# Optimization experiments

Hardware: AMD Instinct MI355X
Metric: run time of the kernel (lower is better)

## Reference

```python
import math
import jax, jax.numpy as jnp
from jax import lax

D_MODEL = 2048
BATCH = 1
SEQ = 16384
DEPTH = 4
DEC_BATCH = 8
DEC_SEQ = 64
PAST_LEN = 2048

CHUNK = 64
N_MIXERS = 3
ROPE_THETA = 10000.0
EPS = 1e-6

A_HD = 64
A_VD = 2 * A_HD
A_HEADS = D_MODEL // A_VD
A_W = A_HEADS * A_VD
Q_BLOCK = 128

R_DK = 256
R_HEADS = D_MODEL // R_DK
R_DV = 2 * R_DK
R_QK = R_HEADS * R_DK
R_V = R_HEADS * R_DV

M_CHUNK = 128
M_GROUPS = 8
M_W = 2 * D_MODEL
M_GD = M_W // M_GROUPS

N_A = (DEPTH + 2) // 3
N_B = (DEPTH + 1) // 3
N_C = DEPTH // 3


def rms_norm(x, w):
    xf = x.astype(jnp.float32)
    y = xf * lax.rsqrt(jnp.mean(xf * xf, axis=-1, keepdims=True) + EPS)
    return (y * w.astype(jnp.float32)).astype(x.dtype)


def rms_norm_plain(x):
    xf = x.astype(jnp.float32)
    return xf * lax.rsqrt(jnp.mean(xf * xf, axis=-1, keepdims=True) + EPS)


def split_heads(x, heads):
    return x.reshape(x.shape[:-1] + (heads, x.shape[-1] // heads))


def rope(x, pos):
    d = x.shape[-1]
    inv = ROPE_THETA ** (-jnp.arange(0, d, 2, dtype=jnp.float32) / d)
    ang = pos.astype(jnp.float32)[:, None] * inv[None, :]
    cos = jnp.cos(ang)[None, :, None, :]
    sin = jnp.sin(ang)[None, :, None, :]
    xf = x.astype(jnp.float32)
    x1, x2 = xf[..., : d // 2], xf[..., d // 2:]
    return jnp.concatenate([x1 * cos - x2 * sin, x2 * cos + x1 * sin], axis=-1).astype(x.dtype)


def diff_lambda(lq1, lk1, lq2, lk2, lam_init):
    f = lambda a: a.astype(jnp.float32)
    return jnp.exp(jnp.sum(f(lq1) * f(lk1))) - jnp.exp(jnp.sum(f(lq2) * f(lk2))) + lam_init


def diff_project(h, pos, w_in, q_gain, k_gain):
    z = h @ w_in
    q, k, v, g = jnp.split(z, 4, axis=-1)
    q = rope(rms_norm(split_heads(q, 2 * A_HEADS), q_gain), pos)
    k = rope(rms_norm(split_heads(k, 2 * A_HEADS), k_gain), pos)
    v = split_heads(v, A_HEADS)
    return q, k, v, g


def diff_attend(q, k, v, q_pos, k_pos, lam):
    b, t = q.shape[:2]
    s_len = k.shape[1]
    sc = jnp.einsum('bthd,bshd->bhts', q.astype(jnp.float32), k.astype(jnp.float32)) * (A_HD ** -0.5)
    visible = k_pos[None, :] < ((q_pos // CHUNK + 1) * CHUNK)[:, None]
    sc = jnp.where(visible[None, None], sc, -jnp.inf)
    p = jax.nn.softmax(sc, axis=-1).reshape(b, A_HEADS, 2, t, s_len)
    a = p[:, :, 0] - lam * p[:, :, 1]
    return jnp.einsum('bhts,bshe->bthe', a, v.astype(jnp.float32))


def diff_output(o, g, sub_gain, lam_init, w_out):
    o = rms_norm(o, sub_gain) * (1.0 - lam_init)
    o = o.reshape(o.shape[:2] + (A_W,)).astype(g.dtype) * jax.nn.silu(g)
    return o @ w_out


def diff_attn_prompt(h, pos, w_in, w_out, q_gain, k_gain, lam, lam_init, sub_gain):
    q, k, v, g = diff_project(h, pos, w_in, q_gain, k_gain)
    b, s = h.shape[:2]
    nb = s // Q_BLOCK
    qb = jnp.moveaxis(q.reshape(b, nb, Q_BLOCK, 2 * A_HEADS, A_HD), 1, 0)
    pb = pos.reshape(nb, Q_BLOCK)
    o = lax.map(lambda blk: diff_attend(blk[0], k, v, blk[1], pos, lam), (qb, pb))
    o = jnp.moveaxis(o, 0, 1).reshape(b, s, A_HEADS, A_VD)
    return diff_output(o, g, sub_gain, lam_init, w_out), k, v


def diff_attn_sample(h, pos, k_past, v_past, w_in, w_out, q_gain, k_gain, lam, lam_init, sub_gain):
    q, k, v, g = diff_project(h, pos, w_in, q_gain, k_gain)
    k_all = jnp.concatenate([k_past.astype(k.dtype), k], axis=1)
    v_all = jnp.concatenate([v_past.astype(v.dtype), v], axis=1)
    k_pos = jnp.arange(k_all.shape[1], dtype=jnp.int32)
    o = diff_attend(q, k_all, v_all, pos, k_pos, lam)
    return diff_output(o, g, sub_gain, lam_init, w_out), k, v


def ret_log_gamma():
    return jnp.log1p(-(2.0 ** (-5.0 - jnp.arange(R_HEADS, dtype=jnp.float32))))


def ret_project(h, pos, w_in):
    z = h @ w_in
    q, k, v, g = jnp.split(z, [R_QK, 2 * R_QK, 2 * R_QK + R_V], axis=-1)
    q = rope(split_heads(q, R_HEADS), pos)
    k = rope(split_heads(k, R_HEADS), pos) * (R_DK ** -0.5)
    v = split_heads(v, R_HEADS)
    return q, k, v, g


def retention_chunk(state, q, k, v):
    L = q.shape[1]
    lg = ret_log_gamma()
    idx = jnp.arange(L, dtype=jnp.float32)
    diff = idx[:, None] - idx[None, :]
    decay = jnp.where(diff >= 0, jnp.exp(lg[:, None, None] * jnp.maximum(diff, 0.0)), 0.0)
    qf, kf, vf = q.astype(jnp.float32), k.astype(jnp.float32), v.astype(jnp.float32)
    inner = jnp.einsum('bihd,bjhd->bhij', qf, kf) * decay[None]
    o = jnp.einsum('bhij,bjhe->bihe', inner, vf)
    cross_decay = jnp.exp(lg[None, :] * (idx[:, None] + 1.0))
    o = o + jnp.einsum('bihd,bhde->bihe', qf, state) * cross_decay[None, :, :, None]
    k_decay = jnp.exp(lg[:, None] * (L - 1.0 - idx[None, :]))
    new_state = state * jnp.exp(lg * L)[None, :, None, None] + jnp.einsum('bjhd,bjhe,hj->bhde', kf, vf, k_decay)
    return new_state, o


def ret_output(o, g, w_out):
    o = rms_norm_plain(o)
    o = o.reshape(o.shape[:2] + (R_V,)).astype(g.dtype) * jax.nn.silu(g)
    return o @ w_out


def retention_prompt(h, pos, w_in, w_out):
    q, k, v, g = ret_project(h, pos, w_in)
    b, s = h.shape[:2]
    nc = s // CHUNK
    to_chunks = lambda a: jnp.moveaxis(a.reshape((b, nc, CHUNK) + a.shape[2:]), 1, 0)
    s0 = jnp.zeros((b, R_HEADS, R_DK, R_DV), jnp.float32)
    s_fin, o = lax.scan(lambda st, xs: retention_chunk(st, xs[0], xs[1], xs[2]), s0,
                        (to_chunks(q), to_chunks(k), to_chunks(v)))
    o = jnp.moveaxis(o, 0, 1).reshape(b, s, R_HEADS, R_DV)
    return ret_output(o, g, w_out), s_fin


def retention_sample(h, pos, state, w_in, w_out):
    q, k, v, g = ret_project(h, pos, w_in)
    s_new, o = retention_chunk(state.astype(jnp.float32), q, k, v)
    return ret_output(o, g, w_out), s_new


def cmlp_branch(h, w_in, w_out, v_gain, w_s, b_s, chunk_len):
    z = h @ w_in
    u, v, g = jnp.split(z, 3, axis=-1)
    v = rms_norm(jax.nn.gelu(v), v_gain)
    b, s = h.shape[:2]
    nc = s // chunk_len
    vc = v.reshape(b, nc, chunk_len, M_GROUPS, M_GD)
    w = jnp.tril(w_s[:, :chunk_len, :chunk_len])
    mix = jnp.einsum('gij,bcjgd->bcigd', w, vc) + b_s[:, :chunk_len].T[None, None, :, :, None]
    y = jax.nn.gelu(u) * mix.reshape(b, s, M_W).astype(u.dtype) * jax.nn.silu(g)
    return y @ w_out, v


def setup_inputs(seed: int = 0) -> dict:
    key = jax.random.key(seed)
    ks = jax.random.split(key, 24)
    nrm = lambda k, shape, scale: jax.random.normal(k, shape, jnp.float32) * scale
    gain = lambda k, shape: 1.0 + 0.01 * jax.random.normal(k, shape, jnp.float32)
    return {
        "x_prompt": nrm(ks[0], (BATCH, SEQ, D_MODEL), 1.0),
        "x_sample": nrm(ks[1], (DEC_BATCH, DEC_SEQ, D_MODEL), 1.0),
        "cache_k_attn": nrm(ks[2], (N_A, DEC_BATCH, PAST_LEN, 2 * A_HEADS, A_HD), 1.0),
        "cache_v_attn": nrm(ks[3], (N_A, DEC_BATCH, PAST_LEN, A_HEADS, A_VD), 1.0),
        "state_ret": nrm(ks[4], (N_B, DEC_BATCH, R_HEADS, R_DK, R_DV), 0.1),
        "norm_w": gain(ks[5], (DEPTH, D_MODEL)),
        "a_w_in": nrm(ks[6], (N_A, D_MODEL, 4 * A_W), D_MODEL ** -0.5),
        "a_w_out": nrm(ks[7], (N_A, A_W, D_MODEL), A_W ** -0.5),
        "a_q_gain": gain(ks[8], (N_A, A_HD)),
        "a_k_gain": gain(ks[9], (N_A, A_HD)),
        "a_lam_q1": nrm(ks[10], (N_A, A_HD), 0.1),
        "a_lam_k1": nrm(ks[11], (N_A, A_HD), 0.1),
        "a_lam_q2": nrm(ks[12], (N_A, A_HD), 0.1),
        "a_lam_k2": nrm(ks[13], (N_A, A_HD), 0.1),
        "a_sub_gain": gain(ks[14], (N_A, A_VD)),
        "r_w_in": nrm(ks[15], (N_B, D_MODEL, 2 * R_QK + 2 * R_V), D_MODEL ** -0.5),
        "r_w_out": nrm(ks[16], (N_B, R_V, D_MODEL), R_V ** -0.5),
        "c_w_in": nrm(ks[17], (N_C, D_MODEL, 3 * M_W), D_MODEL ** -0.5),
        "c_w_out": nrm(ks[18], (N_C, M_W, D_MODEL), M_W ** -0.5),
        "c_v_gain": gain(ks[19], (N_C, M_W)),
        "c_w_s": nrm(ks[20], (N_C, M_GROUPS, M_CHUNK, M_CHUNK), M_CHUNK ** -0.5),
        "c_b_s": 1.0 + nrm(ks[21], (N_C, M_GROUPS, M_CHUNK), 0.1),
    }


def reference(x_prompt, x_sample, cache_k_attn, cache_v_attn, state_ret, norm_w,
              a_w_in, a_w_out, a_q_gain, a_k_gain, a_lam_q1, a_lam_k1, a_lam_q2, a_lam_k2, a_sub_gain,
              r_w_in, r_w_out, c_w_in, c_w_out, c_v_gain, c_w_s, c_b_s):
    hp, hs = x_prompt, x_sample
    s_len = x_prompt.shape[1]
    dec_len = x_sample.shape[1]
    past = cache_k_attn.shape[2]
    pos_p = jnp.arange(s_len, dtype=jnp.int32)
    pos_s = past + jnp.arange(dec_len, dtype=jnp.int32)

    kp_l, vp_l, ks_l, vs_l = [], [], [], []
    sp_l, ss_l, vm_l = [], [], []
    for i in range(DEPTH):
        kind = i % N_MIXERS
        j = i // N_MIXERS
        np_in = rms_norm(hp, norm_w[i])
        ns_in = rms_norm(hs, norm_w[i])
        if kind == 0:
            lam_init = 0.8 - 0.6 * math.exp(-0.3 * i)
            lam = diff_lambda(a_lam_q1[j], a_lam_k1[j], a_lam_q2[j], a_lam_k2[j], lam_init)
            yp, kp, vp = diff_attn_prompt(np_in, pos_p, a_w_in[j], a_w_out[j], a_q_gain[j], a_k_gain[j],
                                          lam, lam_init, a_sub_gain[j])
            ys, kn, vn = diff_attn_sample(ns_in, pos_s, cache_k_attn[j], cache_v_attn[j], a_w_in[j], a_w_out[j],
                                          a_q_gain[j], a_k_gain[j], lam, lam_init, a_sub_gain[j])
            kp_l.append(kp); vp_l.append(vp); ks_l.append(kn); vs_l.append(vn)
        elif kind == 1:
            yp, st_p = retention_prompt(np_in, pos_p, r_w_in[j], r_w_out[j])
            ys, st_s = retention_sample(ns_in, pos_s, state_ret[j], r_w_in[j], r_w_out[j])
            sp_l.append(st_p); ss_l.append(st_s)
        else:
            yp, _ = cmlp_branch(np_in, c_w_in[j], c_w_out[j], c_v_gain[j], c_w_s[j], c_b_s[j], M_CHUNK)
            ys, v_s = cmlp_branch(ns_in, c_w_in[j], c_w_out[j], c_v_gain[j], c_w_s[j], c_b_s[j], dec_len)
            vm_l.append(v_s)
        hp = hp + yp.astype(hp.dtype)
        hs = hs + ys.astype(hs.dtype)

    return (hp, hs, jnp.stack(kp_l), jnp.stack(vp_l), jnp.stack(ks_l), jnp.stack(vs_l),
            jnp.stack(sp_l), jnp.stack(ss_l), jnp.stack(vm_l))
```

## Files before the change

### kernel.hip

```cpp
#include <hip/hip_runtime.h>
#include <cstdio>
#include <cstdint>

__device__ __forceinline__ int lane_now() { int l; asm volatile("v_mbcnt_lo_u32_b32 %0, -1, 0\n\tv_mbcnt_hi_u32_b32 %0, -1, %0" : "=v"(l)); return l; }
namespace pg8 {
#define PG8_LAS __attribute__((address_space(3)))
typedef unsigned short bf16_t;
typedef short bf16x8 __attribute__((ext_vector_type(8)));
typedef float f32x4 __attribute__((ext_vector_type(4)));
typedef unsigned u32x4 __attribute__((ext_vector_type(4)));
constexpr int BM = 256, BK = 64, HALF = 128, HTB = HALF * BK * 2, STAGE_BYTES = 8 * HTB, NXCD = 8, WGM = 8;

__host__ __device__ __forceinline__ int lds_byte(int r, int c) { const int st = (r >> 4) * 2 + (c >> 5), rr = r & 15, cc = c & 31, ob = rr * 64 + cc * 2; return st * 1024 + (ob ^ (((ob >> 9) & 1) << 5)); }
__host__ __device__ __forceinline__ void stage_rc(int b, int& R, int& C) { const int st = b / 1024, sb = b % 1024, swz = sb ^ (((sb >> 9) & 1) << 5); R = (st >> 1) * 16 + swz / 64; C = (st & 1) * 32 + (swz % 64) / 2; }
__host__ __device__ __forceinline__ int perm32(int rho) { const int n = rho >> 4, i = rho & 15; return 8 * (i >> 2) + 4 * n + (i & 3); }

struct Unit { int pm, pn; const char* a; const char* b; };
struct GemmP { int lda, ldb, nt; };

struct StaticOrder {
    int nM, nN, nwg, G, c; const char* A; const char* B; size_t ta, tb;
    __host__ __device__ void init(int nM_, int nN_, int G_, int c_, const void* A_, const void* B_, int lda, int ldb) { nM = nM_; nN = nN_; nwg = nM * nN; G = G_; c = c_; A = (const char*)A_; B = (const char*)B_; ta = (size_t)BM * lda * 2; tb = (size_t)BM * ldb * 2; }
    __host__ __device__ bool next(int i, Unit& u) const {
        const long L = (long)i * G + c; if (L >= nwg) return false;
// ... 35 lines not shown
            for (int m = 0; m < 4; ++m) { const int r = u.pm * BM + ai * HALF + wr * 64 + m * 16 + fr; const float* bp = (r < split) ? base_p + (size_t)r * 2048 : base_s + (size_t)(r - split) * 2048;
#pragma unroll
                for (int bj = 0; bj < 2; ++bj)
#pragma unroll
                    for (int n = 0; n < 2; ++n) bs[m][bj][n] = *(const f32x4*)(bp + col0 + bj * HALF + n * 16); }
#pragma unroll
            for (int m = 0; m < 4; ++m) { const int r = u.pm * BM + ai * HALF + wr * 64 + m * 16 + fr; float* op = out + (size_t)r * 2048;
#pragma unroll
                for (int bj = 0; bj < 2; ++bj)
#pragma unroll
                    for (int n = 0; n < 2; ++n) *(f32x4*)(op + col0 + bj * HALF + n * 16) = bs[m][bj][n] + acc[ai][bj][m][n]; }
            asm volatile("" ::: "memory");
        }
    }
};

template <int MODE> struct EpiResidB {
    static constexpr int BMODE = 1;
    const float* base_p; const float* base_s; bf16_t* HB; float* out; float* SSQ2;
    __device__ __forceinline__ void operator()(const f32x4 (&acc)[2][2][4][2], const Unit& u, int wr, int wc, int fr, int fq) const {
        { const int l_ = lane_now(); fr = l_ & 15; fq = l_ >> 4; }
        const int col0 = u.pn * BM + wc * 32 + 8 * fq;
#pragma unroll
        for (int ai = 0; ai < 2; ++ai) {
            f32x4 b0[4][2], b1[4][2]; u32x4 hb[4][2];
#pragma unroll
            for (int m = 0; m < 4; ++m) { const int r = u.pm * BM + ai * HALF + wr * 64 + m * 16 + fr;
#pragma unroll
                for (int bj = 0; bj < 2; ++bj) {
                    if (MODE == 0) { const float* bp = ((r < 16384) ? base_p + (size_t)r * 2048 : base_s + (size_t)(r - 16384) * 2048) + col0 + bj * HALF; b0[m][bj] = *(const f32x4*)bp; b1[m][bj] = *(const f32x4*)(bp + 4); }
                    else hb[m][bj] = *(const u32x4*)(HB + (size_t)r * 2048 + col0 + bj * HALF); } }
#pragma unroll
            for (int m = 0; m < 4; ++m) { const int r = u.pm * BM + ai * HALF + wr * 64 + m * 16 + fr; float ss = 0.f;
#pragma unroll
                for (int bj = 0; bj < 2; ++bj) { f32x4 h0, h1;
                    if (MODE == 0) { h0 = b0[m][bj] + acc[ai][bj][m][0]; h1 = b1[m][bj] + acc[ai][bj][m][1]; }
                    else { const u32x4 w = hb[m][bj];
                        h0 = (f32x4){__builtin_bit_cast(float, w.x << 16), __builtin_bit_cast(float, w.x & 0xffff0000u), __builtin_bit_cast(float, w.y << 16), __builtin_bit_cast(float, w.y & 0xffff0000u)} + acc[ai][bj][m][0];
                        h1 = (f32x4){__builtin_bit_cast(float, w.z << 16), __builtin_bit_cast(float, w.z & 0xffff0000u), __builtin_bit_cast(float, w.w << 16), __builtin_bit_cast(float, w.w & 0xffff0000u)} + acc[ai][bj][m][1]; }
                    if (MODE == 2) { float* op = out + (size_t)r * 2048 + col0 + bj * HALF; *(f32x4*)op = h0; *(f32x4*)(op + 4) = h1; }
                    else { u32x4 w; w.x = cvt_pk_bf16(h0[0], h0[1]); w.y = cvt_pk_bf16(h0[2], h0[3]); w.z = cvt_pk_bf16(h1[0], h1[1]); w.w = cvt_pk_bf16(h1[2], h1[3]);
                        *(u32x4*)(HB + (size_t)r * 2048 + col0 + bj * HALF) = w;
                        ss += (h0[0] * h0[0] + h0[1] * h0[1]) + (h0[2] * h0[2] + h0[3] * h0[3]) + (h1[0] * h1[0] + h1[1] * h1[1]) + (h1[2] * h1[2] + h1[3] * h1[3]); } }
                if (MODE != 2) { ss += __shfl_xor(ss, 16); ss += __shfl_xor(ss, 32); if (fq == 0) SSQ2[(size_t)r * 32 + u.pn * 4 + wc] = ss; } }
            asm volatile("" ::: "memory");
        }
    }
};

template <class Epi, class Sched, bool ALIGN_EPI = true>
__device__ __forceinline__ void gemm_phase(PG8_LAS unsigned char* lds, const GemmP g, const Sched& S, const Epi& E, int tid) {
    asm volatile("" : "+v"(tid));
    const int wid = __builtin_amdgcn_readfirstlane(tid >> 6), lane = tid & 63, wr = wid >> 2, wc = wid & 3, fr = lane & 15, fq = lane >> 4;
    const int nt = g.nt;
    unsigned voffA[2], voffB[2];
#pragma unroll
    for (int i = 0; i < 2; ++i) { int R, C; stage_rc(tid * 16 + i * 8192, R, C); const int Rb = Epi::BMODE == 2 ? (64 * (R >> 5) + perm32(R & 31)) : Epi::BMODE == 1 ? ((R & ~31) + perm32(R & 31)) : R;
        voffA[i] = (unsigned)(R * g.lda + C) * 2u; voffB[i] = (unsigned)(Rb * g.ldb + C) * 2u; }
    const size_t kstep = (size_t)(BK * 2);
    const size_t hstepA = (size_t)HALF * g.lda * 2, hstepB = (size_t)(Epi::BMODE == 2 ? 32 : HALF) * g.ldb * 2;
    const unsigned ldsw = (unsigned)wid * 1024u;
    const int aoff = lds_byte(wr * 64 + fr, fq * 8), boff = lds_byte(wc * 32 + fr, fq * 8);
#define PG8_SA(b, h) (((b) * 2 + (h)) * HTB)
#define PG8_SB(b, h) ((4 + (b) * 2 + (h)) * HTB)
#define PG8_STAGE(bufoff, gbase, voff) do { _Pragma("unroll") for (int _i = 0; _i < 2; ++_i) \
        __builtin_amdgcn_global_load_lds((const unsigned*)((const char*)(gbase) + (voff)[_i]), (PG8_LAS unsigned*)(lds + (bufoff) + ldsw + _i * 8192), 16, 0, 0); } while (0)
#define PG8_LDA(dst, b, h) do { _Pragma("unroll") for (int m = 0; m < 4; ++m) _Pragma("unroll") for (int k = 0; k < 2; ++k) dst[m][k] = *(const PG8_LAS bf16x8*)(lds + PG8_SA(b, h) + aoff + m * 2048 + k * 1024); } while (0)
#define PG8_LDB(dst, b, h) do { _Pragma("unroll") for (int n = 0; n < 2; ++n) _Pragma("unroll") for (int k = 0; k < 2; ++k) dst[n][k] = *(const PG8_LAS bf16x8*)(lds + PG8_SB(b, h) + boff + n * 2048 + k * 1024); } while (0)
#define PG8_MMA(ai, bj, At, Bt) do { __builtin_amdgcn_s_setprio(1); _Pragma("unroll") for (int m = 0; m < 4; ++m) _Pragma("unroll") for (int n = 0; n < 2; ++n) _Pragma("unroll") for (int k = 0; k < 2; ++k) \
        acc[ai][bj][m][n] = __builtin_amdgcn_mfma_f32_16x16x32_bf16(Bt[n][k], At[m][k], acc[ai][bj][m][n], 0, 0, 0); __builtin_amdgcn_s_setprio(0); } while (0)
#define PG8_WAIT_V(n) asm volatile("s_waitcnt vmcnt(" #n ")" ::: "memory")
#define PG8_WAIT_L(n) asm volatile("s_waitcnt lgkmcnt(" #n ")" ::: "memory")
#define PG8_BAR __builtin_amdgcn_s_barrier()
#define PG8_SCHED __builtin_amdgcn_sched_barrier(0)
    Unit cur, nxt; int ui = 0;
    if (!S.next(0, cur)) return;
    f32x4 acc[2][2][4][2];
#pragma unroll
    for (int a = 0; a < 2; ++a)
#pragma unroll
        for (int b = 0; b < 2; ++b)
#pragma unroll
            for (int m = 0; m < 4; ++m)
#pragma unroll
                for (int n = 0; n < 2; ++n) acc[a][b][m][n] = (f32x4){0.f, 0.f, 0.f, 0.f};
    bf16x8 At[4][2], B0[2][2], B1[2][2];
    const char* cA = cur.a; const char* cB = cur.b;
    S.a_ready(cur);
    PG8_STAGE(PG8_SB(0, 0), cB, voffB); PG8_STAGE(PG8_SB(0, 1), cB + hstepB, voffB); PG8_STAGE(PG8_SA(0, 0), cA, voffA); PG8_STAGE(PG8_SA(0, 1), cA + hstepA, voffA);
    if (wr == 1) PG8_BAR;
    PG8_WAIT_V(2); PG8_BAR;
    PG8_STAGE(PG8_SB(1, 0), cB + kstep, voffB); PG8_STAGE(PG8_SA(1, 0), cA + kstep, voffA); PG8_STAGE(PG8_SB(1, 1), cB + hstepB + kstep, voffB);
    PG8_WAIT_V(6); PG8_BAR;
    for (;;) {
        const bool has_next = S.next(ui + 1, nxt);
        const char* nA = has_next ? nxt.a : cA; const char* nB = has_next ? nxt.b : cB;
        for (int t = 0; t < nt; t += 2) {
            const bool last = (t == nt - 2);
            const char* a1 = cA + (size_t)(t + 1) * kstep;
            const char* a2 = last ? nA : cA + (size_t)(t + 2) * kstep; const char* b2 = last ? nB : cB + (size_t)(t + 2) * kstep;
            const char* a3 = a2 + kstep; const char* b3 = b2 + kstep;
            if (last && has_next) S.a_ready(nxt);
            PG8_LDB(B0, 0, 0); PG8_LDB(B1, 0, 1); PG8_SCHED; PG8_LDA(At, 0, 0); PG8_STAGE(PG8_SA(1, 1), a1 + hstepA, voffA);
            PG8_WAIT_V(8); PG8_WAIT_L(0); PG8_BAR; PG8_MMA(0, 0, At, B0); PG8_MMA(0, 1, At, B1); PG8_BAR; PG8_SCHED;
            PG8_LDA(At, 0, 1); PG8_STAGE(PG8_SB(0, 0), b2, voffB); PG8_STAGE(PG8_SB(0, 1), b2 + hstepB, voffB); PG8_STAGE(PG8_SA(0, 0), a2, voffA);
            PG8_WAIT_V(8); PG8_WAIT_L(0); PG8_BAR; PG8_MMA(1, 0, At, B0); PG8_MMA(1, 1, At, B1); PG8_BAR; PG8_SCHED;
            PG8_LDB(B0, 1, 0); PG8_LDB(B1, 1, 1); PG8_SCHED; PG8_LDA(At, 1, 0); PG8_STAGE(PG8_SA(0, 1), a2 + hstepA, voffA);
// ... 15 lines not shown
        cur = nxt; cA = nA; cB = nB; ++ui;
        if constexpr (ALIGN_EPI) { if (wr == 1) PG8_BAR; }
    }
    PG8_WAIT_V(0);
    if constexpr (!ALIGN_EPI) { if (wr == 0) PG8_BAR; }
    PG8_BAR;
#undef PG8_SA
#undef PG8_SB
#undef PG8_STAGE
#undef PG8_LDA
#undef PG8_LDB
#undef PG8_MMA
#undef PG8_WAIT_V
#undef PG8_WAIT_L
#undef PG8_BAR
#undef PG8_SCHED
}
}

constexpr int NWAVES = 8, NTHR = 512;
constexpr int DM = 2048, MP = 16384, MS = 512, MT = MP + MS, PAST = 2048, DECL = 64, NB = 8;
constexpr int KCROWS = PAST + DECL;
constexpr float EPS = 1e-6f;
constexpr float LOG2E = 1.4426950408889634f;
constexpr float C2 = 0.125f * LOG2E;

enum { I_XP = 0, I_XS, I_CK, I_CV, I_SR, I_NW, I_AWIN, I_AWOUT, I_AQG, I_AKG, I_LQ1, I_LK1, I_LQ2, I_LK2, I_ASG, I_RWIN, I_RWOUT, I_CWIN, I_CWOUT, I_CVG, I_CWS, I_CBS, N_IN };
constexpr size_t O_YP = 0, O_YS = O_YP + (size_t)MP * DM, O_KP = O_YS + (size_t)MS * DM, O_VP = O_KP + 2 * (size_t)MP * DM, O_KS = O_VP + 2 * (size_t)MP * DM, O_VS = O_KS + 2 * (size_t)MS * DM,
                 O_SP = O_VS + 2 * (size_t)MS * DM, O_SS = O_SP + (size_t)8 * 256 * 512, O_VM = O_SS + (size_t)NB * 8 * 256 * 512, O_END = O_VM + (size_t)MS * 4096;

constexpr size_t MiB = 1u << 20;
constexpr size_t WS_CTL = 0, CTL_ZERO_BYTES = 1 * MiB;
constexpr size_t WS_WAIN0 = 8 * MiB, WS_WAOUT0 = 40 * MiB, WS_WRIN = 48 * MiB, WS_WROUT = 96 * MiB, WS_WCIN = 112 * MiB, WS_WCOUT = 160 * MiB, WS_WAIN1 = 176 * MiB, WS_WAOUT1 = 208 * MiB;
constexpr size_t WS_SSQ2 = 2 * MiB;
constexpr size_t WS_HB = 216 * MiB, WS_Z = 282 * MiB;
constexpr size_t WS_XN0 = 348 * MiB;
constexpr size_t WS_QS = 546 * MiB, WS_KP = 612 * MiB, WS_VP = 676 * MiB, WS_KC = 740 * MiB, WS_VC = 806 * MiB, WS_AOA = 872 * MiB;
constexpr size_t WS_KT = 112 * MiB, WS_RG = 282 * MiB, WS_QP = 414 * MiB, WS_KN = 546 * MiB, WS_VS = 612 * MiB, WS_ORET = 900 * MiB;
constexpr size_t WS_GU = 282 * MiB, WS_SG = 414 * MiB, WS_GVT = 546 * MiB, WS_WM = 678 * MiB, WS_SSQ = 744 * MiB, WS_GVS = 752 * MiB;
constexpr size_t WS_GA = 282 * MiB;
constexpr size_t WS_KVX = 184 * MiB;
constexpr size_t WS_TABR = 1040 * MiB, WS_TABA = 1056 * MiB, WS_END = 1060 * MiB;

#define GAS __attribute__((address_space(1)))
#define LAS __attribute__((address_space(3)))
typedef unsigned short bf16;
typedef unsigned v4u __attribute__((ext_vector_type(4)));
typedef unsigned v2u __attribute__((ext_vector_type(2)));
typedef float f32x4 __attribute__((ext_vector_type(4)));
typedef GAS unsigned gu32;
#define RLX_AGENT __ATOMIC_RELAXED, __HIP_MEMORY_SCOPE_AGENT
#define LDS_WAIT() asm volatile("s_waitcnt lgkmcnt(0)" ::: "memory")
#define VM_WAIT() asm volatile("s_waitcnt vmcnt(0)" ::: "memory")
__device__ __forceinline__ unsigned f2bf(float f) { unsigned u = __builtin_bit_cast(unsigned, f); return (u + 0x7fffu + ((u >> 16) & 1u)) >> 16; }
__device__ __forceinline__ unsigned pk2(float lo, float hi) { return f2bf(lo) | (f2bf(hi) << 16); }
__device__ __forceinline__ float bf2f(unsigned short b) { return __builtin_bit_cast(float, (unsigned)b << 16); }
__device__ __forceinline__ float bflo(unsigned w) { return __builtin_bit_cast(float, w << 16); }
__device__ __forceinline__ float bfhi(unsigned w) { return __builtin_bit_cast(float, w & 0xffff0000u); }
__device__ __forceinline__ float silu_f(float x) { return x / (1.f + __expf(-x)); }
__device__ __forceinline__ float gelu_tanh_f(float x) { const float u = 0.7978845608028654f * (x + 0.044715f * x * x * x); return x / (1.f + __expf(-2.f * u)); }
__device__ __forceinline__ float wave_sum(float v) {
#pragma unroll
    for (int o = 1; o < 64; o <<= 1) v += __shfl_xor(v, o);
    return v;
}
__device__ __forceinline__ void row_rstd(const float* ssq, int pm, int wr, int fr, int fq, float (&rs)[2][4]) {
#pragma unroll
    for (int ai = 0; ai < 2; ++ai)
#pragma unroll
        for (int m = 0; m < 4; ++m) {
            if (ssq) { const float* p = ssq + ((size_t)pm * 256 + ai * 128 + wr * 64 + m * 16 + fr) * 32 + 8 * fq; const f32x4 a = *(const f32x4*)p, b = *(const f32x4*)(p + 4);
                float t = ((a.x + a.y) + (a.z + a.w)) + ((b.x + b.y) + (b.z + b.w)); t += __shfl_xor(t, 16); t += __shfl_xor(t, 32); rs[ai][m] = 1.f / sqrtf(t * (1.f / 2048.f) + EPS); }
            else rs[ai][m] = 1.f; }
}
__device__ __forceinline__ void rope_cs(int pos, int i, int nf, float& c, float& s) {
    const float inv = exp2f(-(float)i / (float)nf * 13.287712379549449f);
    const double a = (double)pos * (double)inv * 0.15915494309189535;
    const float r = (float)(a - floor(a));
    c = __builtin_amdgcn_cosf(r); s = __builtin_amdgcn_sinf(r);
}

#define XB_TMO      128
#define XB_XCNT(j)  (256  + 64 * (j))
#define XB_XSUB(j)  (1280 + 64 * (j))
#define XB_XGEN(j)  (2304 + 64 * (j))
#define XB_TOP      3328
#define XB_TOPGEN   3392
#define XCD_BAR_WORDS 3456
#define XB_SPIN_CAP (1u << 22)
__device__ __forceinline__ unsigned xb_ld(unsigned* p)              { return __hip_atomic_load(p, __ATOMIC_RELAXED, __HIP_MEMORY_SCOPE_AGENT); }
__device__ __forceinline__ unsigned xb_add(unsigned* p, unsigned v) { return __hip_atomic_fetch_add(p, v, __ATOMIC_RELAXED, __HIP_MEMORY_SCOPE_AGENT); }
__device__ __forceinline__ unsigned xb_xcc_id() { return (unsigned)__builtin_amdgcn_s_getreg((3 << 11) | 20) & 0xFu; }
#define XB_SPIN(cond, bar) do { unsigned _sp = 0; while (cond) { __builtin_amdgcn_s_sleep(1); \
    if ((++_sp & 255u) == 0u) { if (xb_ld(&(bar)[XB_TMO])) break; if (_sp > XB_SPIN_CAP) { atomicAdd(&(bar)[XB_TMO], 1u); break; } } } } while (0)
struct XcdBarrier { unsigned* bar; unsigned x; volatile LAS unsigned* st; };
__device__ __forceinline__ XcdBarrier xcd_barrier_post(unsigned* bar, volatile LAS unsigned* st) {
    XcdBarrier b; b.bar = bar; b.x = xb_xcc_id(); b.st = st;
    if (threadIdx.x == 0) (void)xb_add(&bar[XB_XCNT(b.x)], 1u);
    return b;
}
__device__ __forceinline__ void xcd_barrier_complete(unsigned* bar, unsigned x, unsigned& nloc, unsigned& nx) {
    const unsigned G = gridDim.x * gridDim.y * gridDim.z;
    unsigned sum, cnt, mine, sp = 0u;
    for (;;) {
        sum = 0u; cnt = 0u; mine = 0u;
#pragma unroll
        for (unsigned j = 0; j < 16; ++j) { const unsigned c = xb_ld(&bar[XB_XCNT(j)]); sum += c; cnt += (c > 0u) ? 1u : 0u; mine = (j == x) ? c : mine; }
        if (sum == G) break;
        __builtin_amdgcn_s_sleep(1);
        if ((++sp & 255u) == 0u) { if (xb_ld(&bar[XB_TMO])) break; if (sp > XB_SPIN_CAP) { atomicAdd(&bar[XB_TMO], 1u); break; } }
    }
    nloc = mine > 0u ? mine : 1u; nx = cnt > 0u ? cnt : 1u;
}
// ... 222 lines not shown
            s0 += e0; s1 += e1; pwn[p >> 2][p & 3] = cvtpk_s(e0, e1);
            DA_PIN(s0); DA_PIN(s1); DA_PIN(pwn[p >> 2]);
            if (p >= 8 && VAR != 6) { const int j = p - 8; kf[j] = *(const __attribute__((address_space(3))) bf16x8*)(kpn + (j >> 1) * 2048 + (j & 1) * 512); }
        }
        DA_SBAR();
    }
    if constexpr (QK) { l_reg += s0 + s1; pw[0] = pwn[0]; pw[1] = pwn[1]; pw[2] = pwn[2]; pw[3] = pwn[3]; }
#undef DA_FOFF
}

template <bool QK, bool PV>
__device__ __forceinline__ void step2(lds_cptr kpn, lds_cptr vp, const bf16x8 (&qr)[4], bf16x8 (&kf)[8], f32x16 (&o)[4], u32x4 (&pw)[4], float& l_reg, const DmaJob& dj,
                                      f32x16& Cn0, f32x16& Cn1, const f32x16& Pp0, const f32x16& Pp1) {
    s16x4 vlo[4], vhi[4];
#define DA_FOFF(f) ((((f) & 3) * 4096) + (((f) >> 2) * 1024))
    if constexpr (!QK) { dma_piece(dj, 0); dma_piece(dj, 1); dma_piece(dj, 2); dma_piece(dj, 3); }
    float s0 = 0.f, s1 = 0.f;
#pragma unroll
    for (int a = 0; a < 8; ++a) {
        if constexpr (PV) { if (a >= 4) { vlo[a - 4] = vtr(vp + DA_FOFF(a - 4)); vhi[a - 4] = vtr(vp + DA_FOFF(a - 4) + 512); DA_SBAR(); } }
        if constexpr (QK) {
            if (a & 1) Cn1 = (a < 2) ? DA_MFMA(kf[a], qr[a >> 1], f32x16{}) : DA_MFMA(kf[a], qr[a >> 1], Cn1);
            else       Cn0 = (a < 2) ? DA_MFMA(kf[a], qr[a >> 1], f32x16{}) : DA_MFMA(kf[a], qr[a >> 1], Cn0);
            if (a < 4) dma_piece(dj, a);
        }
        if constexpr (PV) {
            float x0, x1, x2, x3;
            if (a < 4) { x0 = Pp0[4 * a]; x1 = Pp0[4 * a + 1]; x2 = Pp0[4 * a + 2]; x3 = Pp0[4 * a + 3]; }
            else       { x0 = Pp1[4 * a - 16]; x1 = Pp1[4 * a - 15]; x2 = Pp1[4 * a - 14]; x3 = Pp1[4 * a - 13]; }
            s0 += x0; s1 += x1; s0 += x2; s1 += x3;
            pw[(2 * a) >> 2][(2 * a) & 3] = cvtpk_s(x0, x1); pw[(2 * a + 1) >> 2][(2 * a + 1) & 3] = cvtpk_s(x2, x3);
            DA_PIN(s0); DA_PIN(s1); DA_PIN(pw[(2 * a) >> 2]);
        }
        if constexpr (QK || PV) DA_SBAR();
    }
    if constexpr (PV) l_reg += s0 + s1;
#pragma unroll
    for (int p = 0; p < 16; ++p) {
        if constexpr (PV) {
            const bf16x8 vf = (bf16x8){vlo[p & 3][0], vlo[p & 3][1], vlo[p & 3][2], vlo[p & 3][3], vhi[p & 3][0], vhi[p & 3][1], vhi[p & 3][2], vhi[p & 3][3]};
            o[p & 3] = DA_MFMA(__builtin_bit_cast(bf16x8, pw[p >> 2]), vf, o[p & 3]);
            if (p < 12) { vlo[p & 3] = vtr(vp + DA_FOFF(p + 4)); vhi[p & 3] = vtr(vp + DA_FOFF(p + 4) + 512); }
        }
        if constexpr (QK) {
            if (p < 8) { Cn0[2 * p] = __builtin_amdgcn_exp2f(Cn0[2 * p]); Cn0[2 * p + 1] = __builtin_amdgcn_exp2f(Cn0[2 * p + 1]); DA_PIN(Cn0); }
            else       { Cn1[2 * p - 16] = __builtin_amdgcn_exp2f(Cn1[2 * p - 16]); Cn1[2 * p - 15] = __builtin_amdgcn_exp2f(Cn1[2 * p - 15]); DA_PIN(Cn1); }
            if (p >= 8) { const int j = p - 8; kf[j] = *(const __attribute__((address_space(3))) bf16x8*)(kpn + (j >> 1) * 2048 + (j & 1) * 512); }
        }
        if constexpr (QK || PV) DA_SBAR();
    }
#undef DA_FOFF
}

template <int VAR>
__device__ __forceinline__ void attn_unit(const Unit& u, char* shm, float lam, float one_m_li, const float* sub_gain, int tid) {
    asm volatile("" : "+v"(tid));
    const int lane = tid & 63, r32 = lane & 31, hi = lane >> 5; const int wid = __builtin_amdgcn_readfirstlane(tid >> 6), s = wid >> 2, g = wid & 3;
    const int NT = u.NT; const int wt = u.full ? (g < 2 ? NT - 1 : NT) : (g < 2 ? NT : 0);
    const unsigned lds0 = (unsigned)(uintptr_t)shm;
    float* wsf = (float*)(shm + WSF_OFF) + wid * 64;
    const bf16* ksrc = u.K + (long)lane * DM + wid * 8;
    const bf16* vsrc = u.V + (long)(16 * (wid & 3) + (lane >> 2)) * DM + (wid >> 2) * 32 + (lane & 3) * 8;
    const unsigned kdst = lds0 + wid * 1024, vdst = lds0 + VRING + wid * 1024;
#define DA_DMA_K(t, slot) do { const int tt_ = u.dma0 ? 0 : (t) < NT ? (t) : NT - 1; const bf16* kp_ = ksrc + (long)tt_ * 64 * DM; \
        glds16(kp_, (unsigned)__builtin_amdgcn_readfirstlane(kdst + (slot) * KSLOT)); glds16(kp_ + 64, (unsigned)__builtin_amdgcn_readfirstlane(kdst + 8192 + (slot) * KSLOT)); } while (0)
#define DA_DMA_V(t, slot) do { const int tt_ = u.dma0 ? 0 : (t) < NT ? (t) : NT - 1; const bf16* vp_ = vsrc + (long)tt_ * 64 * DM; \
        glds16(vp_, (unsigned)__builtin_amdgcn_readfirstlane(vdst + (slot) * VSLOT)); glds16(vp_ + 64, (unsigned)__builtin_amdgcn_readfirstlane(vdst + 8192 + (slot) * VSLOT)); } while (0)
    const lds_cptr shm3 = (lds_cptr)shm;
    const lds_cptr kp0 = shm3 + s * 8192 + hi * 1024 + r32 * 16;
    const lds_cptr vp0 = shm3 + VRING + ((lane >> 4) & 1) * 32 + (lane & 3) * 8 + (4 * hi + ((lane & 15) >> 2)) * 64;
    DA_DMA_K(0, 0); DA_DMA_K(1, 1); DA_DMA_K(2, 2); DA_DMA_V(0, 0);
    bf16x8 qr[4];
    { const bf16* Qw = u.Q + (long)(32 * g + r32) * DM + s * 64;
#pragma unroll
      for (int d0 = 0; d0 < 4; ++d0) qr[d0] = (wt > 0) ? *reinterpret_cast<const bf16x8*>(Qw + d0 * 16 + hi * 8) : (bf16x8){0, 0, 0, 0, 0, 0, 0, 0}; }
    asm volatile("" : "+v"(qr[0]), "+v"(qr[1]), "+v"(qr[2]), "+v"(qr[3]));
    f32x16 o[4]; o[0] = f32x16{}; o[1] = f32x16{}; o[2] = f32x16{}; o[3] = f32x16{};
    float l_reg = 0.f;
    u32x4 pw[4]; pw[0] = u32x4{}; pw[1] = u32x4{}; pw[2] = u32x4{}; pw[3] = u32x4{};
    DA_WAIT_BAR(0);
    bf16x8 kf[8];
#pragma unroll
    for (int j = 0; j < 8; ++j) kf[j] = *(const __attribute__((address_space(3))) bf16x8*)(kp0 + (j >> 1) * 2048 + (j & 1) * 512);
    int ks_cur = 0  , vs_prev = 2  ;
#define DA_TOP(t) \
        DA_WAIT_BAR(4);                                          \
        const int ks_next = (ks_cur == 2) ? 0 : ks_cur + 1, vs_cur = (vs_prev == 2) ? 0 : vs_prev + 1, vs_next = (vs_cur == 2) ? 0 : vs_cur + 1; \
        DmaJob dj; { const int tk_ = ((t) + 3) < NT ? ((t) + 3) : NT - 1, tv_ = ((t) + 1) < NT ? ((t) + 1) : NT - 1; dj.kp = ksrc + (long)tk_ * 64 * DM; dj.vp = vsrc + (long)tv_ * 64 * DM; \
          dj.kd0 = (unsigned)__builtin_amdgcn_readfirstlane(kdst + ks_cur * KSLOT); dj.kd1 = dj.kd0 + 8192u; dj.vd0 = (unsigned)__builtin_amdgcn_readfirstlane(vdst + vs_next * VSLOT); dj.vd1 = dj.vd0 + 8192u; }     \
        const lds_cptr kpn = kp0 + ks_next * KSLOT; const lds_cptr vp = vp0 + vs_prev * VSLOT; (void)kpn; (void)vp
#define DA_ROT() do { ks_cur = ks_next; vs_prev = vs_cur; } while (0)
    f32x16 pA0 = f32x16{}, pA1 = f32x16{}, pB0 = f32x16{}, pB1 = f32x16{};
#define DA_IDLE() do { dma_piece(dj, 0); dma_piece(dj, 1); dma_piece(dj, 2); dma_piece(dj, 3); } while (0)
    int t = 0;
    const bool odd = ((wt - 1) & 1) != 0;
    { DA_TOP(0); if (wt > 0) { if (odd) step2<true, false>(kpn, vp, qr, kf, o, pw, l_reg, dj, pB0, pB1, pA0, pA1); else step2<true, false>(kpn, vp, qr, kf, o, pw, l_reg, dj, pA0, pA1, pB0, pB1); } else DA_IDLE(); DA_ROT(); }
    t = 1;
    if (wt > 0 && odd) { DA_TOP(t); step2<true, true>(kpn, vp, qr, kf, o, pw, l_reg, dj, pA0, pA1, pB0, pB1); DA_ROT(); ++t; }
    for (; t + 1 < wt; t += 2) {
        { DA_TOP(t);     step2<true, true>(kpn, vp, qr, kf, o, pw, l_reg, dj, pB0, pB1, pA0, pA1); DA_ROT(); }
        { DA_TOP(t + 1); step2<true, true>(kpn, vp, qr, kf, o, pw, l_reg, dj, pA0, pA1, pB0, pB1); DA_ROT(); }
    }
    if (wt > 0) { DA_TOP(t); step2<false, true>(kpn, vp, qr, kf, o, pw, l_reg, dj, pB0, pB1, pA0, pA1); DA_ROT(); ++t; }
    for (; t <= NT; ++t) { DA_TOP(t); DA_IDLE(); DA_ROT(); }
#undef DA_IDLE
#undef DA_TOP
#undef DA_ROT
    { auto rr = __builtin_amdgcn_permlane32_swap(__float_as_uint(l_reg), __float_as_uint(l_reg), false, false); l_reg = __uint_as_float(rr[0]) + __uint_as_float(rr[1]); }
    if (hi == 0) wsf[r32] = l_reg;
    DA_WAIT_BAR(0);
    float rli[16];
#pragma unroll
    for (int r = 0; r < 16; ++r) { const float lq = wsf[crow(r, hi)]; rli[r] = (s == 0 ? 1.f : -lam) / lq; }
    int le = lane; asm volatile("" : "+v"(le));
    const int r32e = le & 31, hie = le >> 5;
    float* xch = (float*)(shm + g * XCHB);
    if (s == 1 && wt > 0) {
#pragma unroll
        for (int db = 0; db < 4; ++db)
#pragma unroll
            for (int r = 0; r < 16; ++r) xch[(db * 16 + r) * 64 + le] = o[db][r] * rli[r];
    }
    DA_WAIT_BAR(0);
    if (s == 0 && wt > 0) {
#pragma unroll
        for (int db = 0; db < 4; ++db)
#pragma unroll
            for (int r = 0; r < 16; ++r) o[db][r] = o[db][r] * rli[r] + xch[(db * 16 + r) * 64 + le];
        asm volatile("s_waitcnt lgkmcnt(0)" ::: "memory");
#pragma unroll
        for (int db = 0; db < 4; ++db)
#pragma unroll
            for (int r = 0; r < 16; ++r) xch[crow(r, hie) * STP + 32 * db + r32e] = o[db][r];
        asm volatile("s_waitcnt lgkmcnt(0)" ::: "memory");
        const int row = le >> 1, half = le & 1;
        float v[64]; float ss = 0.f;
#pragma unroll
        for (int k = 0; k < 16; ++k) { const f32x4 x = *(const f32x4*)(xch + row * STP + half * 64 + 4 * k); v[4 * k] = x.x; v[4 * k + 1] = x.y; v[4 * k + 2] = x.z; v[4 * k + 3] = x.w; ss += (x.x * x.x + x.y * x.y) + (x.z * x.z + x.w * x.w); }
        ss += __shfl_xor(ss, 1);
        const float sc = one_m_li / sqrtf(ss * (1.f / 128.f) + EPS);
        const bf16* gp = u.G + (long)(32 * g + row) * DM + half * 64; bf16* op = u.AO + (long)(32 * g + row) * DM + half * 64; const float* sg = sub_gain + half * 64;
#pragma unroll
        for (int k = 0; k < 8; ++k) { const v4u g4 = *(const v4u*)(gp + 8 * k); const f32x4 ga = *(const f32x4*)(sg + 8 * k), gb = *(const f32x4*)(sg + 8 * k + 4);
            const float gg[8] = {bflo(g4.x), bfhi(g4.x), bflo(g4.y), bfhi(g4.y), bflo(g4.z), bfhi(g4.z), bflo(g4.w), bfhi(g4.w)};
            const float gn[8] = {ga.x, ga.y, ga.z, ga.w, gb.x, gb.y, gb.z, gb.w}; float y[8];
#pragma unroll
            for (int e = 0; e < 8; ++e) y[e] = v[8 * k + e] * sc * gn[e] * silu_f(gg[e]);
            v4u w; w.x = pk2(y[0], y[1]); w.y = pk2(y[2], y[3]); w.z = pk2(y[4], y[5]); w.w = pk2(y[6], y[7]);
            *(v4u*)(op + 8 * k) = w; }
    }
    DA_WAIT_BAR(0);
#undef DA_DMA_K
#undef DA_DMA_V
}
}
template <int VAR = 0>
__device__ __forceinline__ void attn_fast(Frame& F, const bf16* Qs, const bf16* KP, const bf16* VP, const bf16* KC, const bf16* VC, const bf16* GA  , bf16* AO,
                                          float lam, float one_m_li, const float* sub_gain, int dma0 = 0) {
    const int NU = 2048 + 16 * NB;
    const bool xcd = (F.G == 256);
    for (int i = 0;; ++i) {
        int qb, h, b = -1;
        if (xcd) { const int x = F.bid & 7, r = F.bid >> 3;
            if (i < 8) { h = x + 8 * (i >> 2); const int rr = (i == 0) ? (r ^ 8) : r; qb = 127 - ((i & 3) * 32 + ((i & 1) ? 31 - rr : rr)); }
            else if (i == 8 && (r & 8) == 0) { const int sb = (r & 7) + ((r >> 4) << 3); h = x + 8 * (sb >> 3); b = sb & 7; qb = 0; }
            else break;
        } else { const int idx = i * F.G + ((i & 1) ? F.G - 1 - F.bid : F.bid); if (idx >= NU) break;
            if (idx < 2048) { qb = 127 - (idx >> 4); h = idx & 15; } else { const int j = idx - 2048; b = j >> 4; h = j & 15; qb = 0; } }
        dattn::Unit u; u.dma0 = dma0;
        if (b < 0) { const long row0 = 128L * qb;
            u.Q = Qs + row0 * DM + h * 128; u.K = KP + h * 128; u.V = VP + h * 128; u.G = GA + row0 * DM + h * 128; u.AO = AO + row0 * DM + h * 128; u.NT = 2 * qb + 2; u.full = 1; }
        else { const long row0 = MP + 64L * b;
            u.Q = Qs + row0 * DM + h * 128; u.K = KC + (long)b * KCROWS * DM + h * 128; u.V = VC + (long)b * KCROWS * DM + h * 128; u.G = GA + row0 * DM + h * 128; u.AO = AO + row0 * DM + h * 128; u.NT = KCROWS / 64; u.full = 0; }
        dattn::attn_unit<VAR>(u, (char*)F.lds + RING_OFF, lam, one_m_li, sub_gain, F.tid);
    }
}
constexpr int RBLK = 72;
__device__ __forceinline__ float ret_lg2(int h) { return log2f(1.f - exp2f(-5.f - (float)h)); }
struct EpiRet {
    static constexpr int BMODE = 0;
    pg8::bf16_t* QP; pg8::bf16_t* KN; pg8::bf16_t* KT; pg8::bf16_t* VS; pg8::bf16_t* RG; const float* tab; const float* ssq;
    __device__ __forceinline__ void operator()(const pg8::f32x4 (&acc)[2][2][4][2], const pg8::Unit& u, int wr, int wc, int fr, int fq) const {
        { const int l_ = lane_now(); fr = l_ & 15; fq = l_ >> 4; }
        const int pn = u.pn, pm = u.pm; float rs[2][4]; row_rstd(ssq, pm, wr, fr, fq, rs);
#pragma unroll
        for (int ai = 0; ai < 2; ++ai)
#pragma unroll
            for (int m = 0; m < 4; ++m) {
                const int i = ai * 128 + wr * 64 + m * 16 + fr; const size_t row = (size_t)pm * 256 + i;
                const int J = pm < 64 ? pm : 64 + 4 * (pm - 64) + (i >> 6), jj = pm < 64 ? i : (i & 63), pos = pm < 64 ? (int)row : PAST + (i & 63);
                if (pn < 16) {
                    const int h = pn & 7; const bool isk = pn >= 8; const float sc = isk ? 0.0625f : 1.f;
#pragma unroll
                    for (int n = 0; n < 2; ++n) { const int c1 = wc * 32 + n * 16 + 4 * fq;
                        const pg8::f32x4 t0 = *(const pg8::f32x4*)(tab + ((size_t)pos * 128 + c1) * 2), t1 = *(const pg8::f32x4*)(tab + ((size_t)pos * 128 + c1) * 2 + 4);
                        const pg8::f32x4 x1 = acc[ai][0][m][n] * rs[ai][m], x2 = acc[ai][1][m][n] * rs[ai][m];
                        const float cs[4] = {t0[0], t0[2], t1[0], t1[2]}, sn[4] = {t0[1], t0[3], t1[1], t1[3]}; float o1[4], o2[4];
#pragma unroll
                        for (int e = 0; e < 4; ++e) { o1[e] = (x1[e] * cs[e] - x2[e] * sn[e]) * sc; o2[e] = (x2[e] * cs[e] + x1[e] * sn[e]) * sc; }
                        v2u w1, w2; w1.x = pk2(o1[0], o1[1]); w1.y = pk2(o1[2], o1[3]); w2.x = pk2(o2[0], o2[1]); w2.y = pk2(o2[2], o2[3]);
                        if (!isk) { pg8::bf16_t* p = QP + row * 4096 + h * 512 + 256 + c1; *(v2u*)p = w1; *(v2u*)(p + 128) = w2; }
                        else { pg8::bf16_t* p = KN + row * 2048 + h * 256 + c1; *(v2u*)p = w1; *(v2u*)(p + 128) = w2;
                            pg8::bf16_t* t = KT + ((size_t)(J * 8 + h) * 256 + c1) * 256 + jj;
#pragma unroll
                            for (int e = 0; e < 4; ++e) { t[(size_t)e * 256] = (pg8::bf16_t)f2bf(o1[e]); t[(size_t)(128 + e) * 256] = (pg8::bf16_t)f2bf(o2[e]); } } }
                } else if (pn < 32) {
                    const int h = (pn - 16) >> 1, half = (pn - 16) & 1; const float f = exp2f(-(float)(1 + jj) * ret_lg2(h)) * rs[ai][m];
#pragma unroll
                    for (int bj = 0; bj < 2; ++bj)
#pragma unroll
                        for (int n = 0; n < 2; ++n) { const int dv = half * 256 + bj * 128 + wc * 32 + n * 16 + 4 * fq; pg8::bf16_t* t = VS + ((size_t)(J * 8 + h) * 512 + dv) * 512 + jj;
#pragma unroll
                            for (int e = 0; e < 4; ++e) t[(size_t)e * 512] = (pg8::bf16_t)f2bf(acc[ai][bj][m][n][e] * f); }
                } else {
#pragma unroll
                    for (int bj = 0; bj < 2; ++bj)
#pragma unroll
                        for (int n = 0; n < 2; ++n) { const int c = (pn - 32) * 256 + bj * 128 + wc * 32 + n * 16 + 4 * fq; const pg8::f32x4 x = acc[ai][bj][m][n] * rs[ai][m];
                            v2u w; w.x = pk2(x[0], x[1]); w.y = pk2(x[2], x[3]); *(v2u*)(RG + row * 4096 + c) = w; }
                }
            }
    }
};
__device__ __forceinline__ size_t ret_row0(int J) { return J < 64 ? (size_t)256 * J : (size_t)MP + 64 * (J - 64); }
struct RetQKOrder {
    int G, c; const char* QP; const char* KN;
    __device__ __forceinline__ bool next(int i, pg8::Unit& u) const { const int L = i * G + c; if (L >= RBLK * 8) return false; const int J = L >> 3, h = L & 7; const size_t r0 = ret_row0(J);
        u.pm = J; u.pn = h; u.a = QP + (r0 * 4096 + h * 512 + 256) * 2; u.b = KN + (r0 * 2048 + h * 256) * 2; return true; }
// ... 344 lines not shown
```

Measured before the change: 8.429 ms.

## Prefetch next attention unit's K/V/Q during epilogue and cheapen activation math

The attention unit loop now issues the next unit's K/V DMA and Q loads right after the final barrier, so they overlap the current unit's normalisation and output epilogue. The exchange buffer and wsf scratch move to separate LDS offsets so the prefetched ring is not clobbered, and the trailing barrier is replaced by one after the loop. Separately, bf16 packing switches to the hardware convert, SiLU and GELU use exp2 and rcp intrinsics, and the second wave group gets raised priority in the main loop. This adds LDS aliasing risk and slightly changes rounding and approximation behaviour.

```diff
diff --git a/kernel.hip b/kernel.hip
--- a/kernel.hip
+++ b/kernel.hip
@@ -111,7 +111,7 @@
 __device__ __forceinline__ void gemm_phase(PG8_LAS unsigned char* lds, const GemmP g, const Sched& S, const Epi& E, int tid) {
     asm volatile("" : "+v"(tid));
     const int wid = __builtin_amdgcn_readfirstlane(tid >> 6), lane = tid & 63, wr = wid >> 2, wc = wid & 3, fr = lane & 15, fq = lane >> 4;
-    const int nt = g.nt;
+    int nt = g.nt; asm volatile("" : "+s"(nt));
     unsigned voffA[2], voffB[2];
 #pragma unroll
     for (int i = 0; i < 2; ++i) { int R, C; stage_rc(tid * 16 + i * 8192, R, C); const int Rb = Epi::BMODE == 2 ? (64 * (R >> 5) + perm32(R & 31)) : Epi::BMODE == 1 ? ((R & ~31) + perm32(R & 31)) : R;
@@ -233,13 +233,14 @@
 #define RLX_AGENT __ATOMIC_RELAXED, __HIP_MEMORY_SCOPE_AGENT
 #define LDS_WAIT() asm volatile("s_waitcnt lgkmcnt(0)" ::: "memory")
 #define VM_WAIT() asm volatile("s_waitcnt vmcnt(0)" ::: "memory")
-__device__ __forceinline__ unsigned f2bf(float f) { unsigned u = __builtin_bit_cast(unsigned, f); return (u + 0x7fffu + ((u >> 16) & 1u)) >> 16; }
-__device__ __forceinline__ unsigned pk2(float lo, float hi) { return f2bf(lo) | (f2bf(hi) << 16); }
+typedef float g_f32x2 __attribute__((ext_vector_type(2))); typedef __bf16 g_bf16x2 __attribute__((ext_vector_type(2)));
+__device__ __forceinline__ unsigned pk2(float lo, float hi) { const g_f32x2 v = {lo, hi}; const g_bf16x2 b = __builtin_convertvector(v, g_bf16x2); return __builtin_bit_cast(unsigned, b); }
+__device__ __forceinline__ unsigned f2bf(float f) { return pk2(f, 0.f) & 0xffffu; }
 __device__ __forceinline__ float bf2f(unsigned short b) { return __builtin_bit_cast(float, (unsigned)b << 16); }
 __device__ __forceinline__ float bflo(unsigned w) { return __builtin_bit_cast(float, w << 16); }
 __device__ __forceinline__ float bfhi(unsigned w) { return __builtin_bit_cast(float, w & 0xffff0000u); }
-__device__ __forceinline__ float silu_f(float x) { return x / (1.f + __expf(-x)); }
-__device__ __forceinline__ float gelu_tanh_f(float x) { const float u = 0.7978845608028654f * (x + 0.044715f * x * x * x); return x / (1.f + __expf(-2.f * u)); }
+__device__ __forceinline__ float silu_f(float x) { return x * __builtin_amdgcn_rcpf(1.f + __builtin_amdgcn_exp2f(-LOG2E * x)); }
+__device__ __forceinline__ float gelu_tanh_f(float x) { const float u = (0.7978845608028654f * 2.f * LOG2E) * (x + 0.044715f * x * x * x); return x * __builtin_amdgcn_rcpf(1.f + __builtin_amdgcn_exp2f(-u)); }
 __device__ __forceinline__ float wave_sum(float v) {
 #pragma unroll
     for (int o = 1; o < 64; o <<= 1) v += __shfl_xor(v, o);
@@ -568,13 +569,26 @@
 #undef DA_FOFF
 }
 
+__device__ __forceinline__ void unit_prologue(const Unit& u, unsigned lds0, int lane, int wid, bf16x8 (&qr)[4]) {
+    const int r32 = lane & 31, hi = lane >> 5, s = wid >> 2, g = wid & 3; const int NT = u.NT; const int wt = u.full ? (g < 2 ? NT - 1 : NT) : (g < 2 ? NT : 0);
+    const bf16* ksrc = u.K + (long)lane * DM + wid * 8;
+    const bf16* vsrc = u.V + (long)(16 * (wid & 3) + (lane >> 2)) * DM + (wid >> 2) * 32 + (lane & 3) * 8;
+    const unsigned kdst = lds0 + wid * 1024, vdst = lds0 + VRING + wid * 1024;
+#pragma unroll
+    for (int t = 0; t < 3; ++t) { const int tt_ = t < NT ? t : NT - 1; const bf16* kp_ = ksrc + (long)tt_ * 64 * DM;
+        glds16(kp_, (unsigned)__builtin_amdgcn_readfirstlane(kdst + t * KSLOT)); glds16(kp_ + 64, (unsigned)__builtin_amdgcn_readfirstlane(kdst + 8192 + t * KSLOT)); }
+    glds16(vsrc, (unsigned)__builtin_amdgcn_readfirstlane(vdst)); glds16(vsrc + 64, (unsigned)__builtin_amdgcn_readfirstlane(vdst + 8192));
+    const bf16* Qw = u.Q + (long)(32 * g + r32) * DM + s * 64;
+#pragma unroll
+    for (int d0 = 0; d0 < 4; ++d0) qr[d0] = (wt > 0) ? *reinterpret_cast<const bf16x8*>(Qw + d0 * 16 + hi * 8) : (bf16x8){0, 0, 0, 0, 0, 0, 0, 0};
+}
 template <int VAR>
-__device__ __forceinline__ void attn_unit(const Unit& u, char* shm, float lam, float one_m_li, const float* sub_gain, int tid) {
+__device__ __forceinline__ void attn_unit(const Unit& u, bool has_next, const Unit& nxt, bool prefetched, bf16x8 (&qr)[4], char* shm, float* wsf_base, float lam, float one_m_li, const float* sub_gain, int tid) {
     asm volatile("" : "+v"(tid));
     const int lane = tid & 63, r32 = lane & 31, hi = lane >> 5; const int wid = __builtin_amdgcn_readfirstlane(tid >> 6), s = wid >> 2, g = wid & 3;
     const int NT = u.NT; const int wt = u.full ? (g < 2 ? NT - 1 : NT) : (g < 2 ? NT : 0);
     const unsigned lds0 = (unsigned)(uintptr_t)shm;
-    float* wsf = (float*)(shm + WSF_OFF) + wid * 64;
+    float* wsf = wsf_base + wid * 64;
     const bf16* ksrc = u.K + (long)lane * DM + wid * 8;
     const bf16* vsrc = u.V + (long)(16 * (wid & 3) + (lane >> 2)) * DM + (wid >> 2) * 32 + (lane & 3) * 8;
     const unsigned kdst = lds0 + wid * 1024, vdst = lds0 + VRING + wid * 1024;
@@ -585,11 +599,7 @@
     const lds_cptr shm3 = (lds_cptr)shm;
     const lds_cptr kp0 = shm3 + s * 8192 + hi * 1024 + r32 * 16;
     const lds_cptr vp0 = shm3 + VRING + ((lane >> 4) & 1) * 32 + (lane & 3) * 8 + (4 * hi + ((lane & 15) >> 2)) * 64;
-    DA_DMA_K(0, 0); DA_DMA_K(1, 1); DA_DMA_K(2, 2); DA_DMA_V(0, 0);
-    bf16x8 qr[4];
-    { const bf16* Qw = u.Q + (long)(32 * g + r32) * DM + s * 64;
-#pragma unroll
-      for (int d0 = 0; d0 < 4; ++d0) qr[d0] = (wt > 0) ? *reinterpret_cast<const bf16x8*>(Qw + d0 * 16 + hi * 8) : (bf16x8){0, 0, 0, 0, 0, 0, 0, 0}; }
+    if (!prefetched) unit_prologue(u, lds0, lane, wid, qr);
     asm volatile("" : "+v"(qr[0]), "+v"(qr[1]), "+v"(qr[2]), "+v"(qr[3]));
     f32x16 o[4]; o[0] = f32x16{}; o[1] = f32x16{}; o[2] = f32x16{}; o[3] = f32x16{};
     float l_reg = 0.f;
@@ -608,6 +618,7 @@
 #define DA_ROT() do { ks_cur = ks_next; vs_prev = vs_cur; } while (0)
     f32x16 pA0 = f32x16{}, pA1 = f32x16{}, pB0 = f32x16{}, pB1 = f32x16{};
 #define DA_IDLE() do { dma_piece(dj, 0); dma_piece(dj, 1); dma_piece(dj, 2); dma_piece(dj, 3); } while (0)
+    if (wid >= 4) __builtin_amdgcn_s_setprio(1);
     int t = 0;
     const bool odd = ((wt - 1) & 1) != 0;
     { DA_TOP(0); if (wt > 0) { if (odd) step2<true, false>(kpn, vp, qr, kf, o, pw, l_reg, dj, pB0, pB1, pA0, pA1); else step2<true, false>(kpn, vp, qr, kf, o, pw, l_reg, dj, pA0, pA1, pB0, pB1); } else DA_IDLE(); DA_ROT(); }
@@ -622,22 +633,24 @@
 #undef DA_IDLE
 #undef DA_TOP
 #undef DA_ROT
+    __builtin_amdgcn_s_setprio(0);
     { auto rr = __builtin_amdgcn_permlane32_swap(__float_as_uint(l_reg), __float_as_uint(l_reg), false, false); l_reg = __uint_as_float(rr[0]) + __uint_as_float(rr[1]); }
     if (hi == 0) wsf[r32] = l_reg;
     DA_WAIT_BAR(0);
+    if (has_next) unit_prologue(nxt, lds0, lane, wid, qr);
     float rli[16];
 #pragma unroll
     for (int r = 0; r < 16; ++r) { const float lq = wsf[crow(r, hi)]; rli[r] = (s == 0 ? 1.f : -lam) / lq; }
     int le = lane; asm volatile("" : "+v"(le));
     const int r32e = le & 31, hie = le >> 5;
-    float* xch = (float*)(shm + g * XCHB);
+    float* xch = (float*)(shm + 65536 + g * XCHB);
     if (s == 1 && wt > 0) {
 #pragma unroll
         for (int db = 0; db < 4; ++db)
 #pragma unroll
             for (int r = 0; r < 16; ++r) xch[(db * 16 + r) * 64 + le] = o[db][r] * rli[r];
     }
-    DA_WAIT_BAR(0);
+    asm volatile("s_waitcnt lgkmcnt(0)\n\ts_barrier" ::: "memory");
     if (s == 0 && wt > 0) {
 #pragma unroll
         for (int db = 0; db < 4; ++db)
@@ -665,7 +678,6 @@
             v4u w; w.x = pk2(y[0], y[1]); w.y = pk2(y[2], y[3]); w.z = pk2(y[4], y[5]); w.w = pk2(y[6], y[7]);
             *(v4u*)(op + 8 * k) = w; }
     }
-    DA_WAIT_BAR(0);
 #undef DA_DMA_K
 #undef DA_DMA_V
 }
@@ -675,21 +687,28 @@
                                           float lam, float one_m_li, const float* sub_gain, int dma0 = 0) {
     const int NU = 2048 + 16 * NB;
     const bool xcd = (F.G == 256);
-    for (int i = 0;; ++i) {
-        int qb, h, b = -1;
-        if (xcd) { const int x = F.bid & 7, r = F.bid >> 3;
-            if (i < 8) { h = x + 8 * (i >> 2); const int rr = (i == 0) ? (r ^ 8) : r; qb = 127 - ((i & 3) * 32 + ((i & 1) ? 31 - rr : rr)); }
-            else if (i == 8 && (r & 8) == 0) { const int sb = (r & 7) + ((r >> 4) << 3); h = x + 8 * (sb >> 3); b = sb & 7; qb = 0; }
-            else break;
-        } else { const int idx = i * F.G + ((i & 1) ? F.G - 1 - F.bid : F.bid); if (idx >= NU) break;
-            if (idx < 2048) { qb = 127 - (idx >> 4); h = idx & 15; } else { const int j = idx - 2048; b = j >> 4; h = j & 15; qb = 0; } }
-        dattn::Unit u; u.dma0 = dma0;
-        if (b < 0) { const long row0 = 128L * qb;
-            u.Q = Qs + row0 * DM + h * 128; u.K = KP + h * 128; u.V = VP + h * 128; u.G = GA + row0 * DM + h * 128; u.AO = AO + row0 * DM + h * 128; u.NT = 2 * qb + 2; u.full = 1; }
-        else { const long row0 = MP + 64L * b;
-            u.Q = Qs + row0 * DM + h * 128; u.K = KC + (long)b * KCROWS * DM + h * 128; u.V = VC + (long)b * KCROWS * DM + h * 128; u.G = GA + row0 * DM + h * 128; u.AO = AO + row0 * DM + h * 128; u.NT = KCROWS / 64; u.full = 0; }
-        dattn::attn_unit<VAR>(u, (char*)F.lds + RING_OFF, lam, one_m_li, sub_gain, F.tid);
-    }
+#define ATTN_GET(i_, u_, ok_) do { int qb = 0, h = 0, b = -1; ok_ = true; \
+        if (xcd) { const int x = F.bid & 7, r = F.bid >> 3; \
+            if ((i_) < 8) { h = x + 8 * ((i_) >> 2); const int rr = ((i_) == 0) ? (r ^ 8) : r; qb = 127 - (((i_) & 3) * 32 + (((i_) & 1) ? 31 - rr : rr)); } \
+            else if ((i_) == 8 && (r & 8) == 0) { const int sb = (r & 7) + ((r >> 4) << 3); h = x + 8 * (sb >> 3); b = sb & 7; } \
+            else ok_ = false; \
+        } else { const int idx = (i_) * F.G + (((i_) & 1) ? F.G - 1 - F.bid : F.bid); if (idx >= NU) ok_ = false; \
+            else if (idx < 2048) { qb = 127 - (idx >> 4); h = idx & 15; } else { const int j = idx - 2048; b = j >> 4; h = j & 15; } } \
+        u_.dma0 = 0; \
+        if (ok_) { if (b < 0) { const long row0 = 128L * qb; \
+            u_.Q = Qs + row0 * DM + h * 128; u_.K = KP + h * 128; u_.V = VP + h * 128; u_.G = GA + row0 * DM + h * 128; u_.AO = AO + row0 * DM + h * 128; u_.NT = 2 * qb + 2; u_.full = 1; } \
+          else { const long row0 = MP + 64L * b; \
+            u_.Q = Qs + row0 * DM + h * 128; u_.K = KC + (long)b * KCROWS * DM + h * 128; u_.V = VC + (long)b * KCROWS * DM + h * 128; u_.G = GA + row0 * DM + h * 128; u_.AO = AO + row0 * DM + h * 128; u_.NT = KCROWS / 64; u_.full = 0; } } } while (0)
+    dattn::Unit u, nx; bool have; ATTN_GET(0, u, have);
+    dattn::bf16x8 qr[4]; bool pre = false;
+    float* wsf_base = (float*)((char*)F.lds + MISC_OFF + 1024);
+    for (int i = 0; have; ++i) {
+        bool hn; ATTN_GET(i + 1, nx, hn);
+        dattn::attn_unit<VAR>(u, hn, nx, pre, qr, (char*)F.lds + RING_OFF, wsf_base, lam, one_m_li, sub_gain, F.tid);
+        u = nx; have = hn; pre = true;
+    }
+    __syncthreads();
+#undef ATTN_GET
 }
 constexpr int RBLK = 72;
 __device__ __forceinline__ float ret_lg2(int h) { return log2f(1.f - exp2f(-5.f - (float)h)); }
```

After: 8.230 ms. 1.02x faster.
